# Kernel tuning notes

Measured on AMD Instinct MI355X. Metric: run time of the kernel, lower is better.

Reference implementation:

```python
"""One inference step of a hybrid decoder layer stack (Hymba-style parallel head groups).

Each layer: RMSNorm -> single combined input projection whose columns are partitioned
between two parallel head groups reading the same normalised input:
  A) Griffin RG-LRU recurrent group (12 heads x 128): gelu gate branch * RG-LRU(conv4(x_a))
  B) short gated convolution group (8 channel groups x 128): B * conv3(C * v)
Each group output gets a per-head RMSNorm; the outputs are concatenated and sent through
ONE output projection, added to the residual. Then RMSNorm -> gated MLP whose gate branch
passes a causal depthwise width-3 convolution before GeLU (ConvFFN), residual add.
A final RMSNorm closes the trunk. 16 learned meta tokens are prepended to prompt sequences.

Inputs:
  x_prompt        (BATCH, SEQ, D_MODEL)
  x_sample        (DEC_BATCH, DEC_SEQ, D_MODEL)
  state_lru_h     (DEPTH, DEC_BATCH, D_A)              RG-LRU hidden state
  state_lru_conv  (DEPTH, DEC_BATCH, CONV_A-1, D_A)    last 3 pre-conv rows of RG-LRU branch
  state_sconv     (DEPTH, DEC_BATCH, CONV_B-1, D_B)    last 2 rows of C*v (short-conv input)
  state_ffn_conv  (DEPTH, DEC_BATCH, CONV_F-1, D_FF)   last 2 up-projected gate rows of ConvFFN
  meta_tokens     (N_META, D_MODEL)
  per-layer weights stacked on a leading DEPTH axis, g_final (D_MODEL,)

Output tuple:
  y_prompt            (BATCH, SEQ, D_MODEL)
  y_sample            (DEC_BATCH, DEC_SEQ, D_MODEL)
  new_p_lru_h         (DEPTH, BATCH, D_A)
  new_p_lru_conv      (DEPTH, BATCH, CONV_A-1, D_A)
  new_p_sconv         (DEPTH, BATCH, CONV_B-1, D_B)
  new_p_ffn_conv      (DEPTH, BATCH, CONV_F-1, D_FF)
  new_s_lru_h         (DEPTH, DEC_BATCH, D_A)
  new_s_lru_conv      (DEPTH, DEC_BATCH, CONV_A-1, D_A)
  new_s_sconv         (DEPTH, DEC_BATCH, CONV_B-1, D_B)
  new_s_ffn_conv      (DEPTH, DEC_BATCH, CONV_F-1, D_FF)
"""
import jax, jax.numpy as jnp
from jax import lax

D_MODEL = 2048
BATCH = 4
SEQ = 2048
DEPTH = 1
DEC_BATCH = 128
DEC_SEQ = 8

N_META = 16
D_A = 1536
LRU_BLOCK = 128
N_LRU_BLOCKS = D_A // LRU_BLOCK
CONV_A = 4
LRU_C = 8.0
D_B = 1024
N_SC_GROUPS = 8
CONV_B = 3
D_MIX = D_A + D_B
D_IN = 2 * D_A + 3 * D_B
D_FF = 3 * D_MODEL
CONV_F = 3
EPS = 1e-6


def rmsnorm(x, g):
    xf = x.astype(jnp.float32)
    ms = jnp.mean(xf * xf, axis=-1, keepdims=True)
    return (xf * lax.rsqrt(ms + EPS) * g.astype(jnp.float32)).astype(x.dtype)


def group_rmsnorm(y, g, n_groups):
    shp = y.shape
    yf = y.astype(jnp.float32).reshape(shp[:-1] + (n_groups, shp[-1] // n_groups))
    ms = jnp.mean(yf * yf, axis=-1, keepdims=True)
    yn = (yf * lax.rsqrt(ms + EPS)).reshape(shp)
    return (yn * g.astype(jnp.float32)).astype(y.dtype)


def causal_dwconv(x, buf, w):
    width = w.shape[0]
    t_len = x.shape[1]
    xp = jnp.concatenate([buf.astype(x.dtype), x], axis=1)
    w = w.astype(x.dtype)
    y = xp[:, 0:t_len] * w[0]
    for k in range(1, width):
        y = y + xp[:, k:k + t_len] * w[k]
    return y, xp[:, t_len:]


def rg_lru(x, h0, w_gate_a, b_gate_a, w_gate_x, b_gate_x, lam):
    bsz, t_len, _ = x.shape
    xf = x.astype(jnp.float32)
    xb = xf.reshape(bsz, t_len, N_LRU_BLOCKS, LRU_BLOCK)
    r = jax.nn.sigmoid(jnp.einsum("btnk,nkj->btnj", xb, w_gate_a.astype(jnp.float32)).reshape(bsz, t_len, D_A)
                       + b_gate_a.astype(jnp.float32))
    i = jax.nn.sigmoid(jnp.einsum("btnk,nkj->btnj", xb, w_gate_x.astype(jnp.float32)).reshape(bsz, t_len, D_A)
                       + b_gate_x.astype(jnp.float32))
    log_a = -LRU_C * r * jax.nn.softplus(-lam.astype(jnp.float32))
    a = jnp.exp(log_a)
    u = jnp.sqrt(-jnp.expm1(2.0 * log_a)) * (i * xf)

    def step(h, au):
        a_t, u_t = au
        h = a_t * h + u_t
        return h, h

    h_last, hs = lax.scan(step, h0.astype(jnp.float32),
                          (jnp.swapaxes(a, 0, 1), jnp.swapaxes(u, 0, 1)))
    return jnp.swapaxes(hs, 0, 1), h_last


def hybrid_layer(x, st_h, st_rconv, st_sconv, st_fconv,
                 g_mix, w_in, conv_a_w, conv_a_b, w_gate_a, b_gate_a, w_gate_x, b_gate_x,
                 lru_lambda, conv_b_w, g_out_a, g_out_b, w_o, g_ffn, w_up, conv_f_w,
                 conv_f_b, w_down):
    xn = rmsnorm(x, g_mix)
    z = jnp.einsum("btd,de->bte", xn, w_in)
    xa, ga, gb, gc, vb = jnp.split(z, [D_A, 2 * D_A, 2 * D_A + D_B, 2 * D_A + 2 * D_B], axis=-1)
    xa_c, new_rconv = causal_dwconv(xa, st_rconv, conv_a_w)
    xa_c = xa_c + conv_a_b
    hs, new_h = rg_lru(xa_c, st_h, w_gate_a, b_gate_a, w_gate_x, b_gate_x, lru_lambda)
    y_a = jax.nn.gelu(ga) * hs.astype(x.dtype)
    u = gc * vb
    uc, new_sconv = causal_dwconv(u, st_sconv, conv_b_w)
    y_b = gb * uc
    y_mix = jnp.concatenate([group_rmsnorm(y_a, g_out_a, N_LRU_BLOCKS),
                             group_rmsnorm(y_b, g_out_b, N_SC_GROUPS)], axis=-1)
    x = x + jnp.einsum("bte,ed->btd", y_mix, w_o)
    xn2 = rmsnorm(x, g_ffn)
    up = jnp.einsum("btd,df->btf", xn2, w_up)
    gate, val = jnp.split(up, [D_FF], axis=-1)
    gate_c, new_fconv = causal_dwconv(gate, st_fconv, conv_f_w)
    hid = jax.nn.gelu(gate_c + conv_f_b) * val
    x = x + jnp.einsum("btf,fd->btd", hid, w_down)
    return x, new_h, new_rconv, new_sconv, new_fconv


def setup_inputs(seed: int = 0) -> dict:
    key = jax.random.key(seed)
    ks = jax.random.split(key, 32)
    f32 = jnp.float32
    L = DEPTH

    def nrm(k, shape, scale):
        return jax.random.normal(k, shape, f32) * scale

    a0 = jax.random.uniform(ks[15], (L, D_A), f32, 0.9, 0.999)
    return {
        "x_prompt": nrm(ks[0], (BATCH, SEQ, D_MODEL), 1.0),
        "x_sample": nrm(ks[1], (DEC_BATCH, DEC_SEQ, D_MODEL), 1.0),
        "state_lru_h": nrm(ks[2], (L, DEC_BATCH, D_A), 0.5),
        "state_lru_conv": nrm(ks[3], (L, DEC_BATCH, CONV_A - 1, D_A), 1.0),
        "state_sconv": nrm(ks[4], (L, DEC_BATCH, CONV_B - 1, D_B), 1.0),
        "state_ffn_conv": nrm(ks[5], (L, DEC_BATCH, CONV_F - 1, D_FF), 1.0),
        "meta_tokens": nrm(ks[6], (N_META, D_MODEL), 1.0),
        "g_mix": 1.0 + nrm(ks[7], (L, D_MODEL), 0.02),
        "w_in": nrm(ks[8], (L, D_MODEL, D_IN), D_MODEL ** -0.5),
        "conv_a_w": nrm(ks[9], (L, CONV_A, D_A), CONV_A ** -0.5),
        "conv_a_b": nrm(ks[10], (L, D_A), 0.02),
        "w_gate_a": nrm(ks[11], (L, N_LRU_BLOCKS, LRU_BLOCK, LRU_BLOCK), LRU_BLOCK ** -0.5),
        "b_gate_a": nrm(ks[12], (L, D_A), 0.02),
        "w_gate_x": nrm(ks[13], (L, N_LRU_BLOCKS, LRU_BLOCK, LRU_BLOCK), LRU_BLOCK ** -0.5),
        "b_gate_x": nrm(ks[14], (L, D_A), 0.02),
        "lru_lambda": jnp.log(a0) - jnp.log1p(-a0),
        "conv_b_w": nrm(ks[16], (L, CONV_B, D_B), CONV_B ** -0.5),
        "g_out_a": 1.0 + nrm(ks[17], (L, D_A), 0.02),
        "g_out_b": 1.0 + nrm(ks[18], (L, D_B), 0.02),
        "w_o": nrm(ks[19], (L, D_MIX, D_MODEL), D_MIX ** -0.5),
        "g_ffn": 1.0 + nrm(ks[20], (L, D_MODEL), 0.02),
        "w_up": nrm(ks[21], (L, D_MODEL, 2 * D_FF), D_MODEL ** -0.5),
        "conv_f_w": nrm(ks[22], (L, CONV_F, D_FF), CONV_F ** -0.5),
        "conv_f_b": nrm(ks[23], (L, D_FF), 0.02),
        "w_down": nrm(ks[24], (L, D_FF, D_MODEL), D_FF ** -0.5),
        "g_final": 1.0 + nrm(ks[25], (D_MODEL,), 0.02),
    }


def reference(x_prompt, x_sample, state_lru_h, state_lru_conv, state_sconv, state_ffn_conv,
              meta_tokens, g_mix, w_in, conv_a_w, conv_a_b, w_gate_a, b_gate_a, w_gate_x,
              b_gate_x, lru_lambda, conv_b_w, g_out_a, g_out_b, w_o, g_ffn, w_up, conv_f_w,
              conv_f_b, w_down, g_final):
    dt = x_prompt.dtype
    meta = jnp.broadcast_to(meta_tokens.astype(dt)[None], (BATCH, N_META, D_MODEL))
    xp = jnp.concatenate([meta, x_prompt], axis=1)
    xs = x_sample
    zero_h = jnp.zeros((BATCH, D_A), jnp.float32)
    zero_rconv = jnp.zeros((BATCH, CONV_A - 1, D_A), dt)
    zero_sconv = jnp.zeros((BATCH, CONV_B - 1, D_B), dt)
    zero_fconv = jnp.zeros((BATCH, CONV_F - 1, D_FF), dt)

    p_h, p_rc, p_sc, p_fc = [], [], [], []
    s_h, s_rc, s_sc, s_fc = [], [], [], []
    for l in range(DEPTH):
        lw = (g_mix[l], w_in[l], conv_a_w[l], conv_a_b[l], w_gate_a[l], b_gate_a[l],
              w_gate_x[l], b_gate_x[l], lru_lambda[l], conv_b_w[l], g_out_a[l], g_out_b[l],
              w_o[l], g_ffn[l], w_up[l], conv_f_w[l], conv_f_b[l], w_down[l])
        xp, h1, rc1, sc1, fc1 = hybrid_layer(xp, zero_h, zero_rconv, zero_sconv, zero_fconv, *lw)
        xs, h2, rc2, sc2, fc2 = hybrid_layer(xs, state_lru_h[l], state_lru_conv[l],
                                             state_sconv[l], state_ffn_conv[l], *lw)
        p_h.append(h1); p_rc.append(rc1); p_sc.append(sc1); p_fc.append(fc1)
        s_h.append(h2); s_rc.append(rc2); s_sc.append(sc2); s_fc.append(fc2)

    y_prompt = rmsnorm(xp, g_final)[:, N_META:]
    y_sample = rmsnorm(xs, g_final)
    return (y_prompt, y_sample,
            jnp.stack(p_h), jnp.stack(p_rc), jnp.stack(p_sc), jnp.stack(p_fc),
            jnp.stack(s_h), jnp.stack(s_rc), jnp.stack(s_sc), jnp.stack(s_fc))
```

## Files before the change

kernel.hip:

```cpp
#include <hip/hip_runtime.h>
#include <cstdio>

#ifndef MK_N_LAUNCHES
#define MK_N_LAUNCHES 1
#endif

#define LAS __attribute__((address_space(3)))
#define CAS __attribute__((address_space(4)))
typedef unsigned short bf16_t;
typedef short bf16x8 __attribute__((ext_vector_type(8)));
typedef float f32x4 __attribute__((ext_vector_type(4)));
typedef unsigned u32x4 __attribute__((ext_vector_type(4)));
typedef unsigned u32x2 __attribute__((ext_vector_type(2)));

constexpr int D = 2048, NMETA = 16, SEQ = 2048, TP = SEQ + NMETA, NB = 4, MPR = NB * TP;
constexpr int NS = 128, TS = 8, MSR = NS * TS, M = MPR + MSR;
constexpr int MP = 9472;
constexpr int DA = 1536, DB = 1024, DIN = 6144, DMIX = 2560, DFF = 6144, NH = 12;
constexpr float EPS = 1e-6f;
constexpr int NCH = 33;
constexpr size_t O_YP = 0, O_YS = O_YP + (size_t)NB * SEQ * D, O_PH = O_YS + (size_t)MSR * D, O_PRC = O_PH + NB * DA,
                 O_PSC = O_PRC + NB * 3 * DA, O_PFC = O_PSC + NB * 2 * DB, O_SH = O_PFC + NB * 2 * DFF, O_SRC = O_SH + NS * DA,
                 O_SSC = O_SRC + (size_t)NS * 3 * DA, O_SFC = O_SSC + (size_t)NS * 2 * DB, O_END = O_SFC + (size_t)NS * 2 * DFF;
constexpr size_t MiB = 1u << 20;
// ... 52 lines not shown
    int is_s, seq, t; row_decode(r, is_s, seq, t);
    if (is_s) return xs + (size_t)(r - MPR) * D;
    return t < NMETA ? meta + (size_t)t * D : xp + ((size_t)seq * SEQ + (t - NMETA)) * D;
}
__device__ __forceinline__ float* y_row_ptr(float* out, int r) {
    if (r >= M) return nullptr;
    int is_s, seq, t; row_decode(r, is_s, seq, t);
    if (is_s) return out + O_YS + (size_t)(r - MPR) * D;
    return t < NMETA ? nullptr : out + O_YP + ((size_t)seq * SEQ + (t - NMETA)) * D;
}

namespace pg8 {
constexpr int BM = 256, BK = 64, HALF = 128, HTB = HALF * BK * 2, STAGE_BYTES = 8 * HTB, NXCD = 8, WGM = 8;
__host__ __device__ __forceinline__ int lds_byte(int r, int c) { const int st = (r >> 4) * 2 + (c >> 5), rr = r & 15, cc = c & 31, ob = rr * 64 + cc * 2; return st * 1024 + (ob ^ (((ob >> 9) & 1) << 5)); }
__host__ __device__ __forceinline__ void stage_rc(int b, int& R, int& C) { const int st = b / 1024, sb = b % 1024, swz = sb ^ (((sb >> 9) & 1) << 5); R = (st >> 1) * 16 + swz / 64; C = (st & 1) * 32 + (swz % 64) / 2; }
struct Unit { int pm, pn, kb, nk, piece, lu; };
struct Gemm { const bf16_t* A; const bf16_t* Bt; int nM, nN, K; size_t a_tstep, a_hstep; };
struct StaticOrder {
    int nM, nN, nwg, G, c, nt, split, nfull, nleft, limit = 1 << 20, first = 0;
    __device__ __forceinline__ void init(int nM_, int nN_, int G_, int c_, int nt_, int split_) { nM = nM_; nN = nN_; nwg = nM * nN; G = G_; c = c_; nt = nt_; nfull = (nwg / G) * G; nleft = nwg - nfull;
        split = (split_ > 1 && nleft > 0 && nleft * split_ <= G && (nt / split_) * split_ == nt && ((nt / split_) & 1) == 0) ? split_ : 1; }
    __device__ __forceinline__ void map(int L, Unit& u) const {
        int wgid = L; { const int q = nwg / NXCD, r = nwg % NXCD, xcd = wgid % NXCD, off = wgid / NXCD; wgid = (xcd < r ? xcd * (q + 1) : r * (q + 1) + (xcd - r) * q) + off; }
        const int nig = WGM * nN, gid = wgid / nig, rem = wgid - gid * nig, fm = gid * WGM, glast = nM % WGM;
        if (nM - fm >= WGM || glast == 0) { u.pm = fm + (rem & (WGM - 1)); u.pn = rem / WGM; }
        else { u.pm = fm + rem % glast; u.pn = rem / glast; }
    }
    __device__ __forceinline__ bool next(int i, Unit& u) const {
        u.kb = 0; u.nk = nt; u.piece = -1; u.lu = 0;
        i += first; if (i >= limit) return false;
        const long L = (long)i * G + c;
        if (L < nfull || split == 1) { if (L >= nwg) return false; map((int)L, u); return true; }
        if (L >= nfull + G || c >= nleft * split) return false;
        u.lu = c % nleft; u.piece = c / nleft; u.nk = nt / split; u.kb = u.piece * u.nk; map(nfull + u.lu, u); return true;
    }
};

template <int P, int A, int Mi>
__device__ __forceinline__ void reduce_rowgroup(f32x4 (&acc)[2][2][4][2], const float* slab0, int tid) {
    const float* sp = slab0 + (size_t)((A * 4 + Mi) * 4) * 8192 + tid * 4;
#pragma unroll
    for (int b = 0; b < 2; ++b)
#pragma unroll
        for (int n = 0; n < 2; ++n) {
// ... 182 lines not shown
                        u32x4 w; w.x = cvt_pk_bf16(v0[0], v0[1]); w.y = cvt_pk_bf16(v0[2], v0[3]); w.z = cvt_pk_bf16(v1[0], v1[1]); w.w = cvt_pk_bf16(v1[2], v1[3]);
                        *(u32x4*)(z + (size_t)r * DIN + col0 + bj * 128) = w;
                        if (so) { *(f32x4*)(so + col0 + bj * 128) = v0; *(f32x4*)(so + col0 + bj * 128 + 4) = v1; }
                    }
                }
            }
    }
};
struct EpiX1 {
    static constexpr bool SPLIT = true;
    const float *xp, *xs, *meta; float* out; bf16_t* x1b; float* ssq;
    __device__ __forceinline__ void operator()(const Acc& acc, const pg8::Unit& u, int wr, int wc, int fr, int fq, unsigned gmask = 0xffu) const {
        asm volatile("" : "+v"(fr), "+v"(fq));
        const int col0 = u.pn * 256 + wc * 32 + 8 * fq;
#pragma unroll
        for (int ai = 0; ai < 2; ++ai)
#pragma unroll
            for (int m = 0; m < 4; ++m) {
                if (!((gmask >> (ai * 4 + m)) & 1u)) continue;
                const int r = u.pm * 256 + ai * 128 + wr * 64 + m * 16 + fr;
                const bool valid = r < M;
                const float* xr = x_row_ptr(xp, xs, meta, valid ? r : 0);
                float* yd = y_row_ptr(out, r);
                float ss = 0.f;
#pragma unroll
                for (int bj = 0; bj < 2; ++bj) {
                    const int c = col0 + bj * 128;
                    const f32x4 v0 = acc[ai][bj][m][0] + *(const f32x4*)(xr + c), v1 = acc[ai][bj][m][1] + *(const f32x4*)(xr + c + 4);
                    ss += (v0[0] * v0[0] + v0[1] * v0[1]) + (v0[2] * v0[2] + v0[3] * v0[3]) + (v1[0] * v1[0] + v1[1] * v1[1]) + (v1[2] * v1[2] + v1[3] * v1[3]);
                    if (yd) { *(f32x4*)(yd + c) = v0; *(f32x4*)(yd + c + 4) = v1; }
                    if (valid) { u32x4 w; w.x = cvt_pk_bf16(v0[0], v0[1]); w.y = cvt_pk_bf16(v0[2], v0[3]); w.z = cvt_pk_bf16(v1[0], v1[1]); w.w = cvt_pk_bf16(v1[2], v1[3]);
                        *(u32x4*)(x1b + (size_t)r * D + c) = w; }
                }
                ss += __shfl_xor(ss, 16); ss += __shfl_xor(ss, 32);
                if (valid && fq == 0) ssq[(size_t)r * 32 + u.pn * 4 + wc] = ss;
            }
    }
};
struct EpiOut {
    static constexpr bool SPLIT = true;
    float* out;
    __device__ __forceinline__ void operator()(const Acc& acc, const pg8::Unit& u, int wr, int wc, int fr, int fq, unsigned gmask = 0xffu) const {
        asm volatile("" : "+v"(fr), "+v"(fq));
        const int col0 = u.pn * 256 + wc * 32 + 8 * fq;
#pragma unroll
        for (int ai = 0; ai < 2; ++ai)
#pragma unroll
            for (int m = 0; m < 4; ++m) {
                if (!((gmask >> (ai * 4 + m)) & 1u)) continue;
                const int r = u.pm * 256 + ai * 128 + wr * 64 + m * 16 + fr;
                float* yd = y_row_ptr(out, r);
                if (yd) {
#pragma unroll
                    for (int bj = 0; bj < 2; ++bj) {
                        const int c = col0 + bj * 128;
                        const f32x4 v0 = acc[ai][bj][m][0] + *(const f32x4*)(yd + c), v1 = acc[ai][bj][m][1] + *(const f32x4*)(yd + c + 4);
                        *(f32x4*)(yd + c) = v0; *(f32x4*)(yd + c + 4) = v1;
                    }
                }
            }
    }
};
struct EpiFFN {
    static constexpr bool SPLIT = false;
    const float *ssq, *cw, *cb, *st_fc; bf16_t* hid; float* out;
    __device__ __forceinline__ void operator()(Acc& acc, const pg8::Unit& u, int wr, int wc, int fr, int fq) const {
        asm volatile("" : "+v"(fr), "+v"(fq));
        const int gbase = 252 * u.pm - 2 + 126 * wr;
        const int f0 = 128 * u.pn + 32 * wc + 8 * fq;
#pragma unroll
        for (int ai = 0; ai < 2; ++ai)
#pragma unroll
            for (int m = 0; m < 4; ++m) {
                int r = gbase + 64 * ai + 16 * m + fr; r = r < 0 ? 0 : (r >= M ? M - 1 : r);
                const float* sp = ssq + (size_t)r * 32 + 8 * fq;
                const f32x4 a = *(const f32x4*)sp, b = *(const f32x4*)(sp + 4);
                float s = ((a[0] + a[1]) + (a[2] + a[3])) + ((b[0] + b[1]) + (b[2] + b[3]));
                s += __shfl_xor(s, 16); s += __shfl_xor(s, 32);
                const float rs = __builtin_amdgcn_rsqf(s * (1.0f / D) + EPS);
#pragma unroll
                for (int bj = 0; bj < 2; ++bj)
#pragma unroll
                    for (int n = 0; n < 2; ++n) acc[ai][bj][m][n] *= rs;
                if (m & 1) __builtin_amdgcn_sched_barrier(0);
            }
        const f32x4 w0a = *(const f32x4*)(cw + f0), w0b = *(const f32x4*)(cw + f0 + 4);
        const f32x4 w1a = *(const f32x4*)(cw + DFF + f0), w1b = *(const f32x4*)(cw + DFF + f0 + 4);
        const f32x4 w2a = *(const f32x4*)(cw + 2 * DFF + f0), w2b = *(const f32x4*)(cw + 2 * DFF + f0 + 4);
        const f32x4 bba = *(const f32x4*)(cb + f0), bbb = *(const f32x4*)(cb + f0 + 4);
#pragma unroll
        for (int ai = 0; ai < 2; ++ai)
#pragma unroll
            for (int m = 0; m < 4; ++m) {
                const int j = 64 * ai + 16 * m + fr, r = gbase + j;
                const bool valid = (j >= 2) && (r < M);
                const f32x4 c0 = acc[ai][0][m][0], c1 = acc[ai][0][m][1];
                const int pai = (m == 0) ? (ai == 0 ? 0 : ai - 1) : ai, pm_ = (m == 0) ? (ai == 0 ? 0 : 3) : m - 1;
                const f32x4 q0 = acc[pai][0][pm_][0], q1 = acc[pai][0][pm_][1];
                f32x4 p1a, p1b, p2a, p2b;
#pragma unroll
                for (int e = 0; e < 4; ++e) {
                    p1a[e] = dppf<0x111>(dppf<0x121>(0.f, q0[e]), c0[e]); p1b[e] = dppf<0x111>(dppf<0x121>(0.f, q1[e]), c1[e]);
                    p2a[e] = dppf<0x112>(dppf<0x122>(0.f, q0[e]), c0[e]); p2b[e] = dppf<0x112>(dppf<0x122>(0.f, q1[e]), c1[e]);
                }
                int is_s, seq, t; row_decode(valid ? r : 0, is_s, seq, t);
                if (valid && t < 2) {
                    f32x4 s0a = (f32x4){0.f, 0.f, 0.f, 0.f}, s0b = s0a, s1a = s0a, s1b = s0a;
                    if (is_s) { const float* sp = st_fc + (size_t)seq * 2 * DFF + f0; s0a = *(const f32x4*)sp; s0b = *(const f32x4*)(sp + 4); s1a = *(const f32x4*)(sp + DFF); s1b = *(const f32x4*)(sp + DFF + 4); }
                    if (t == 0) { p1a = s1a; p1b = s1b; p2a = s0a; p2b = s0b; } else { p2a = s1a; p2b = s1b; }
                }
                const f32x4 ga = w0a * p2a + w1a * p1a + w2a * c0 + bba, gb = w0b * p2b + w1b * p1b + w2b * c1 + bbb;
                const f32x4 va = acc[ai][1][m][0], vb = acc[ai][1][m][1];
                if (valid) {
                    u32x4 w;
                    w.x = cvt_pk_bf16(gelu_tanh(ga[0]) * va[0], gelu_tanh(ga[1]) * va[1]); w.y = cvt_pk_bf16(gelu_tanh(ga[2]) * va[2], gelu_tanh(ga[3]) * va[3]);
                    w.z = cvt_pk_bf16(gelu_tanh(gb[0]) * vb[0], gelu_tanh(gb[1]) * vb[1]); w.w = cvt_pk_bf16(gelu_tanh(gb[2]) * vb[2], gelu_tanh(gb[3]) * vb[3]);
                    *(u32x4*)(hid + (size_t)r * DFF + f0) = w;
                    const int T = is_s ? TS : TP;
                    if (t >= T - 2) { float* so = out + (is_s ? O_SFC : O_PFC) + ((size_t)seq * 2 + (t - (T - 2))) * DFF + f0; *(f32x4*)so = c0; *(f32x4*)(so + 4) = c1; }
                }
                __builtin_amdgcn_sched_barrier(0);
            }
    }
};

__device__ __forceinline__ int invperm32(int q) { return 16 * ((q >> 2) & 1) + 4 * (q >> 3) + (q & 3); }
__device__ __forceinline__ void p0_transpose_item(const float* W, int K, int N, const float* kscale, bf16_t* WT, int mode, LAS float* scr, int item, int lane) {
    const int nblk = N / 32, kb = item / nblk, nb = item % nblk, k0 = 64 * kb, n0 = 32 * nb;
    float v[32];
    const float* src = W + (size_t)(k0 + (lane >> 5)) * N + n0 + (lane & 31);
#pragma unroll
    for (int i = 0; i < 32; ++i) v[i] = src[(size_t)(2 * i) * N];
#pragma unroll
    for (int i = 0; i < 32; ++i) scr[(2 * i + (lane >> 5)) * 33 + (lane & 31)] = v[i];
    asm volatile("s_waitcnt lgkmcnt(0)" ::: "memory");
    int rbase = n0;
// ... 35 lines not shown
      for (int m = gw; m < M; m += NGW) {
          const f32x4* xr = (const f32x4*)x_row_ptr(p.x_prompt, p.x_sample, p.meta, m) + lane;
          f32x4 v[8]; float s = 0.f;
#pragma unroll
          for (int j = 0; j < 8; ++j) { v[j] = xr[64 * j]; s += (v[j][0] * v[j][0] + v[j][1] * v[j][1]) + (v[j][2] * v[j][2] + v[j][3] * v[j][3]); }
          s = wave_sum(s);
          if (lane == 0) rstd1[m] = __builtin_amdgcn_rsqf(s * (1.0f / D) + EPS);
          u32x2* o = (u32x2*)(xb + (size_t)m * D) + lane;
#pragma unroll
          for (int j = 0; j < 8; ++j) { u32x2 w; w.x = cvt_pk_bf16(v[j][0], v[j][1]); w.y = cvt_pk_bf16(v[j][2], v[j][3]); o[64 * j] = w; }
      } }
}

__device__ __forceinline__ void branch_b(PRef p, int G) {
    const bf16_t* z = (const bf16_t*)(p.ws + WS_Z); bf16_t* ym = (bf16_t*)(p.ws + WS_YM);
    const int total = M * 128;
    for (int idx = blockIdx.x * 512 + opaque_tid(); idx < total; idx += G * 512) {
        const int m = idx >> 7, g = idx & 127, ch = 8 * g;
        int is_s, seq, t; row_decode(m, is_s, seq, t);
        float u[3][8];
#pragma unroll
        for (int k = 0; k < 3; ++k) {
            const int tt = t - 2 + k;
            if (tt >= 0) {
                float a[8], b[8];
                unpack8(*(const u32x4*)(z + (size_t)(m - 2 + k) * DIN + 4096 + ch), a); unpack8(*(const u32x4*)(z + (size_t)(m - 2 + k) * DIN + 5120 + ch), b);
#pragma unroll
                for (int e = 0; e < 8; ++e) u[k][e] = a[e] * b[e];
            } else if (is_s) {
                const float* sp = p.st_sc + ((size_t)seq * 2 + (tt + 2)) * DB + ch; const f32x4 a = *(const f32x4*)sp, b = *(const f32x4*)(sp + 4);
#pragma unroll
                for (int e = 0; e < 4; ++e) { u[k][e] = a[e]; u[k][4 + e] = b[e]; }
            } else {
#pragma unroll
                for (int e = 0; e < 8; ++e) u[k][e] = 0.f;
            }
        }
        float gb[8]; unpack8(*(const u32x4*)(z + (size_t)m * DIN + 3072 + ch), gb);
        float y[8]; float ss = 0.f;
#pragma unroll
        for (int e = 0; e < 8; ++e) {
            const float uc = p.conv_b_w[ch + e] * u[0][e] + p.conv_b_w[DB + ch + e] * u[1][e] + p.conv_b_w[2 * DB + ch + e] * u[2][e];
            y[e] = gb[e] * uc; ss += y[e] * y[e];
        }
        ss = sum16(ss);
        const float rn = __builtin_amdgcn_rsqf(ss * (1.0f / 128.0f) + EPS);
#pragma unroll
        for (int e = 0; e < 8; ++e) y[e] = y[e] * rn * p.g_out_b[ch + e];
        *(u32x4*)(ym + (size_t)m * DMIX + DA + ch) = pack8(y);
        const int T = is_s ? TS : TP;
        if (t >= T - 2) { float* so = p.out + (is_s ? O_SSC : O_PSC) + ((size_t)seq * 2 + (t - (T - 2))) * DB + ch;
            *(f32x4*)so = (f32x4){u[2][0], u[2][1], u[2][2], u[2][3]}; *(f32x4*)(so + 4) = (f32x4){u[2][4], u[2][5], u[2][6], u[2][7]}; }
    }
}

constexpr int LW_STRIDE = 272, L_WA = 0, L_WX = 128 * LW_STRIDE, L_CT = 2 * 128 * LW_STRIDE, L_LRU_END = L_CT + 9 * 128 * 4;
static_assert(L_LRU_END <= 131072, "mixer LDS");
constexpr int LRU_WG_PER_HEAD = 19, LRU_NSEG = 33, LRU_PITEMS = NB * LRU_NSEG, LRU_SITEMS = MSR / 64;
static_assert(LRU_WG_PER_HEAD * 8 >= LRU_PITEMS + LRU_SITEMS, "waves per head");

template <int CTRL, int BANK> __device__ __forceinline__ float dppfb(float old, float src) {
    return __builtin_bit_cast(float, __builtin_amdgcn_update_dpp(__builtin_bit_cast(int, old), __builtin_bit_cast(int, src), CTRL, 0xF, BANK, false));
}
__device__ __forceinline__ float bcast15(float x, int lane) {
    return __builtin_bit_cast(float, __builtin_amdgcn_ds_bpermute(((lane & 48) | 15) << 2, __builtin_bit_cast(int, x)));
}
__device__ __forceinline__ void scan16(float& P, float& S) {
// ... 42 lines not shown
#pragma unroll
                    for (int ks = 0; ks < 4; ++ks) {
                        const f32x4 P0 = *(const f32x4*)(tp + 32 * ks), P1 = *(const f32x4*)(tp + 32 * ks + 4), S0 = *(const f32x4*)(tp + DA + 32 * ks), S1 = *(const f32x4*)(tp + DA + 32 * ks + 4);
#pragma unroll
                        for (int e = 0; e < 8; ++e) {
                            float P = have ? (e < 4 ? P0[e & 3] : P1[e & 3]) : 1.f, S = have ? (e < 4 ? S0[e & 3] : S1[e & 3]) : 0.f;
                            scan16(P, S);
                            const float Pc = bcast15(P, lane), Sc = bcast15(S, lane);
                            hin[ks][e] = __builtin_fmaf(Pc, hin[ks][e], Sc);
                        }
                    }
                }
            }
        }
    }
#pragma unroll 1
    for (int blk = 0; blk < nblk; ++blk) {
        const int r = r0 + 16 * blk + fr;
        const int t8 = fr & 7, sq = (r - MPR) >> 3;
        u32x4 x4[4], g4[4];
#pragma unroll
        for (int ks = 0; ks < 4; ++ks) { x4[ks] = *(const u32x4*)(z + (size_t)r * DIN + gch + 32 * ks); if constexpr (PASS == 2) g4[ks] = *(const u32x4*)(z + (size_t)r * DIN + DA + gch + 32 * ks); }
        float xc[4][8];
        bf16x8 bfrag[4];
#pragma unroll
        for (int ks = 0; ks < 4; ++ks) {
            float xf[8]; unpack8(x4[ks], xf);
            const f32x4 w0a = *(const LAS f32x4*)(CT + 0 * 128 + 32 * ks), w0b = *(const LAS f32x4*)(CT + 0 * 128 + 32 * ks + 4);
            const f32x4 w1a = *(const LAS f32x4*)(CT + 1 * 128 + 32 * ks), w1b = *(const LAS f32x4*)(CT + 1 * 128 + 32 * ks + 4);
            const f32x4 w2a = *(const LAS f32x4*)(CT + 2 * 128 + 32 * ks), w2b = *(const LAS f32x4*)(CT + 2 * 128 + 32 * ks + 4);
            const f32x4 w3a = *(const LAS f32x4*)(CT + 3 * 128 + 32 * ks), w3b = *(const LAS f32x4*)(CT + 3 * 128 + 32 * ks + 4);
            const f32x4 cba = *(const LAS f32x4*)(CT + 4 * 128 + 32 * ks), cbb = *(const LAS f32x4*)(CT + 4 * 128 + 32 * ks + 4);
            if constexpr (IS_S) {
                const float* sp = p.st_rc + (size_t)sq * 3 * DA + gch + 32 * ks;
                const f32x4 b0a = *(const f32x4*)sp, b0b = *(const f32x4*)(sp + 4), b1a = *(const f32x4*)(sp + DA), b1b = *(const f32x4*)(sp + DA + 4), b2a = *(const f32x4*)(sp + 2 * DA), b2b = *(const f32x4*)(sp + 2 * DA + 4);
#pragma unroll
                for (int e = 0; e < 8; ++e) {
// ... 103 lines not shown
            for (int i = tid; i < 2 * 128 * 16; i += 512) { const int g = i >> 11, row = (i >> 4) & 127, c16 = i & 15;
                *(LAS u32x4*)(lds + g * L_WX + row * LW_STRIDE + c16 * 16) = *(const u32x4*)(wg + (((size_t)g * NH + n) * 128 + row) * 128 + c16 * 8); }
            LAS float* CTw = (LAS float*)(lds + L_CT);
            for (int i = tid; i < 9 * 128; i += 512) { const int k = i >> 7, c = i & 127, ch = n * 128 + c;
                float vv;
                if (k < 4) vv = p.conv_a_w[k * DA + ch]; else if (k == 4) vv = p.conv_a_b[ch]; else if (k == 5) vv = p.b_gate_a[ch]; else if (k == 6) vv = p.b_gate_x[ch];
                else if (k == 7) vv = log1pf(__expf(-p.lam[ch])); else vv = p.g_out_a[ch];
                CTw[i] = vv; }
        }
        __syncthreads();
        const int wi = (v % LRU_WG_PER_HEAD) * 8 + wave;
        if (wi < LRU_PITEMS) lru_wave_item<PASS, false>(p, lds, n, wi / LRU_NSEG, wi % LRU_NSEG);
        else if (PASS == 2 && wi < LRU_PITEMS + LRU_SITEMS) lru_wave_item<PASS, true>(p, lds, n, wi - LRU_PITEMS, 0);
    }
    if (G == 256 && (int)blockIdx.x >= MIX_IDLE_WG0) convert_items(p, lds, ((int)blockIdx.x - MIX_IDLE_WG0) * 8 + wave, (G - MIX_IDLE_WG0) * 8, PASS == 1 ? IT_S1 : IT_S2, PASS == 1 ? IT_S2 : IT_S3);
    if (PASS == 1) branch_b(p, G);
}

__device__ __forceinline__ void final_phase(PRef p, int G, float* probe_dst = nullptr) {
    const int tid_ = opaque_tid(), lane = tid_ & 63, gw = blockIdx.x * 8 + (tid_ >> 6), NGW = G * 8;
    f32x4 gf[8];
#pragma unroll
    for (int j = 0; j < 8; ++j) gf[j] = ((const f32x4*)p.g_final)[lane + 64 * j];
    for (int r = gw; r < NB * SEQ + MSR; r += NGW) {
        f32x4* yr = (f32x4*)(p.out + (size_t)r * D) + lane;
        f32x4 v[8]; float s = 0.f;
#pragma unroll
        for (int j = 0; j < 8; ++j) { v[j] = yr[64 * j]; s += (v[j][0] * v[j][0] + v[j][1] * v[j][1]) + (v[j][2] * v[j][2] + v[j][3] * v[j][3]); }
        s = wave_sum(s);
        const float rs = __builtin_amdgcn_rsqf(s * (1.0f / D) + EPS);
        f32x4* yo = probe_dst ? (f32x4*)(probe_dst + (size_t)r * D) + lane : yr;
// ... 52 lines not shown
            const unsigned tg = og / nx;
            if (og + 1u == (tg + 1u) * nx) xb_add(&bar[XB_TOPGEN], 1u);
            else XB_SPIN(xb_ld(&bar[XB_TOPGEN]) == tg, bar);
            __builtin_amdgcn_fence(__ATOMIC_ACQUIRE, "agent");
            xb_add(&bar[XB_XGEN(b.x)], 1u);
            asm volatile("s_waitcnt vmcnt(0)" ::: "memory");
        } else {
            XB_SPIN(xb_ld(&bar[XB_XGEN(b.x)]) == gen, bar);
            __builtin_amdgcn_fence(__ATOMIC_ACQUIRE, "agent");
            asm volatile("s_waitcnt vmcnt(0)" ::: "memory");
        }
    }
    __syncthreads();
}

constexpr int LDS_BYTES = 132096;
constexpr int N_PHASES = 8;
__global__ void __launch_bounds__(512, 2) hymba_fwd(Params p) {
    extern __shared__ __attribute__((aligned(16))) unsigned char lds_raw[];
    LAS unsigned char* lds = (LAS unsigned char*)lds_raw;
    constexpr int G = GRID;
    if ((int)gridDim.x != GRID) return;
    const CAS Params* kp = (const CAS Params*)__builtin_amdgcn_kernarg_segment_ptr();
#define P_HERE (*({ const CAS Params* q_ = kp; asm volatile("" : "+s"(q_)); q_; }))
    unsigned char* ws = p.ws;
    volatile LAS unsigned* misc = (volatile LAS unsigned*)(lds + 131072);
    if (threadIdx.x < 8) misc[threadIdx.x] = 0u;
    __syncthreads();
    XcdBarrier bar = xcd_barrier_post((unsigned*)ws, misc);
    const int lo = p.ph_lo, hi = p.ph_hi;
#ifndef PH_MASK
#define PH_MASK 0xff
#endif
#define IN(k) (((PH_MASK >> (k)) & 1) && lo <= (k) && (k) < hi)
#define SEAM(k) do { if (IN(k) && IN((k) + 1)) xcd_barrier(bar); } while (0)
#ifndef REP_MASK
#define REP_MASK 0x00
#endif
#define REPEAT(k) for (int rep_ = 0; rep_ < ((((REP_MASK) >> (k)) & 1) ? 2 : 1); ++rep_, (rep_ < ((((REP_MASK) >> (k)) & 1) ? 2 : 1) ? xcd_barrier(bar) : (void)0))
    if (IN(0)) REPEAT(0) phase0(P_HERE, lds, G);
    SEAM(0);
    if (IN(1)) REPEAT(1) {
        pg8::Gemm g{(const bf16_t*)(ws + WS_XB) + (size_t)16 * D, (const bf16_t*)(ws + WS_WIN), MP / 256, DIN / 256, D, (size_t)256 * D * 2, (size_t)128 * D * 2};
        pg8::StaticOrder S; S.init(g.nM, g.nN, G, (int)blockIdx.x, D / 64, 1);
        PRef q = P_HERE; EpiZ E{(const float*)(ws + WS_RS1), (bf16_t*)(ws + WS_Z), q.out};
        pg8::gemm_phase<EpiZ, false, true, true>(lds, g, S, E, nullptr, nullptr);
        if ((int)blockIdx.x >= P1_TAIL_WG0 && G == 256) convert_items(P_HERE, lds, ((int)blockIdx.x - P1_TAIL_WG0) * 8 + (opaque_tid() >> 6), (G - P1_TAIL_WG0) * 8, IT_O, IT_S1);
        else if (G != 256) convert_items(P_HERE, lds, (int)blockIdx.x * 8 + (opaque_tid() >> 6), G * 8, IT_O, IT_S3);
    }
    SEAM(1);
    if (IN(2)) REPEAT(2) mixer_phase<1>(P_HERE, lds, G);
    SEAM(2);
    if (IN(3)) REPEAT(3) mixer_phase<2>(P_HERE, lds, G);
    SEAM(3);
    if (IN(4)) REPEAT(4) {
        pg8::Gemm g{(const bf16_t*)(ws + WS_YM), (const bf16_t*)(ws + WS_WO), MP / 256, D / 256, DMIX, (size_t)256 * DMIX * 2, (size_t)128 * DMIX * 2};
        pg8::StaticOrder S; S.init(g.nM, g.nN, G, (int)blockIdx.x, DMIX / 64, P4_SPLIT);
        PRef q = P_HERE; EpiX1 E{q.x_prompt, q.x_sample, q.meta, q.out, (bf16_t*)(ws + WS_XB) + (size_t)16 * D, (float*)(ws + WS_SSQ)};
        pg8::gemm_phase<EpiX1, false, true, true>(lds, g, S, E, (float*)(ws + WS_Z), (unsigned*)ws + CW_TK4);
        if ((int)blockIdx.x >= P4_TAIL_WG0 && G == 256) convert_items(P_HERE, lds, ((int)blockIdx.x - P4_TAIL_WG0) * 8 + (opaque_tid() >> 6), (G - P4_TAIL_WG0) * 8, IT_S3, IT_G);
        else if (G != 256) convert_items(P_HERE, lds, (int)blockIdx.x * 8 + (opaque_tid() >> 6), G * 8, IT_S3, IT_G);
    }
    SEAM(4);
    if (IN(5)) REPEAT(5) {
        pg8::Gemm g{(const bf16_t*)(ws + WS_XB) + (size_t)14 * D, (const bf16_t*)(ws + WS_WUP), 37, 2 * DFF / 256, D, (size_t)252 * D * 2, (size_t)64 * D * 2};
        pg8::StaticOrder S; S.init(g.nM, g.nN, G, (int)blockIdx.x, D / 64, 1);
        PRef q = P_HERE; EpiFFN E{(const float*)(ws + WS_SSQ), q.conv_f_w, q.conv_f_b, q.st_fc, (bf16_t*)(ws + WS_Z), q.out};
        if ((REP_MASK >> 10) & 1) { pg8::gemm_phase<EpiFFN, true, true, true>(lds, g, S, E, nullptr, nullptr, true); xcd_barrier(bar); }
        pg8::gemm_phase<EpiFFN, true, true, true>(lds, g, S, E, nullptr, nullptr);
    }
    SEAM(5);
    if (IN(6)) {
        pg8::Gemm g{(const bf16_t*)(ws + WS_Z), (const bf16_t*)(ws + WS_WDN), MP / 256, D / 256, DFF, (size_t)256 * DFF * 2, (size_t)128 * DFF * 2};
        pg8::StaticOrder S; S.init(g.nM, g.nN, G, (int)blockIdx.x, DFF / 64, P6_SPLIT);
        PRef q = P_HERE; EpiOut E{q.out};
        if ((REP_MASK >> 6) & 1) { pg8::gemm_phase<EpiOut, false, true, true>(lds, g, S, E, (float*)(ws + WS_WIN), (unsigned*)ws + CW_TK6, true); xcd_barrier(bar); }
        if ((REP_MASK >> 9) & 1) { pg8::StaticOrder S3; S3.init(g.nM, g.nN, G, (int)blockIdx.x, DFF / 64, P6_SPLIT); S3.first = 1; EpiOut E3{(float*)(ws + WS_END)};
            pg8::gemm_phase<EpiOut, false, true, true>(lds, g, S3, E3, (float*)(ws + WS_WIN), (unsigned*)ws + CW_TK6 + 64 * 64); xcd_barrier(bar); }
        if ((REP_MASK >> 8) & 1) { pg8::StaticOrder S2; S2.init(g.nM, g.nN, G, (int)blockIdx.x, DFF / 64, 1); S2.limit = 1; EpiOut E2{(float*)(ws + WS_END)};
            pg8::gemm_phase<EpiOut, false, true, true>(lds, g, S2, E2, nullptr, nullptr); xcd_barrier(bar); }
        pg8::gemm_phase<EpiOut, false, true, true>(lds, g, S, E, (float*)(ws + WS_WIN), (unsigned*)ws + CW_TK6);
    }
    SEAM(6);
// ... 31 lines not shown
```

Before: 1.165 ms.

## Prefetch residual loads, precompute FFN rstd table in LDS, batch short-conv rows

Several independent epilogue and mixer changes. The X1 and Out GEMM epilogues now load all residual rows for a row group before using them, so global load latency overlaps. The FFN epilogue reads per-row RMS scales from an LDS table built before the GEMM, replacing per-tile ssq reads and shuffles, and it skips the state loads for prompt-only tiles. branch_b now processes 4 rows per thread and reuses the conv window loads across them. The LRU pass software-prefetches the next block's inputs. LDS usage grows and register pressure rises.

```diff
diff --git a/kernel.hip b/kernel.hip
--- a/kernel.hip
+++ b/kernel.hip
@@ -1,6 +1,9 @@
 #include <hip/hip_runtime.h>
 #include <cstdio>
 
+#ifndef REP_MASK
+#define REP_MASK 0x00
+#endif
 #ifndef MK_N_LAUNCHES
 #define MK_N_LAUNCHES 1
 #endif
@@ -90,7 +93,7 @@
 constexpr int BM = 256, BK = 64, HALF = 128, HTB = HALF * BK * 2, STAGE_BYTES = 8 * HTB, NXCD = 8, WGM = 8;
 __host__ __device__ __forceinline__ int lds_byte(int r, int c) { const int st = (r >> 4) * 2 + (c >> 5), rr = r & 15, cc = c & 31, ob = rr * 64 + cc * 2; return st * 1024 + (ob ^ (((ob >> 9) & 1) << 5)); }
 __host__ __device__ __forceinline__ void stage_rc(int b, int& R, int& C) { const int st = b / 1024, sb = b % 1024, swz = sb ^ (((sb >> 9) & 1) << 5); R = (st >> 1) * 16 + swz / 64; C = (st & 1) * 32 + (swz % 64) / 2; }
-struct Unit { int pm, pn, kb, nk, piece, lu; };
+struct Unit { int pm, pn, kb, nk, piece, lu, idx; };
 struct Gemm { const bf16_t* A; const bf16_t* Bt; int nM, nN, K; size_t a_tstep, a_hstep; };
 struct StaticOrder {
     int nM, nN, nwg, G, c, nt, split, nfull, nleft, limit = 1 << 20, first = 0;
@@ -103,7 +106,7 @@
         else { u.pm = fm + rem % glast; u.pn = rem / glast; }
     }
     __device__ __forceinline__ bool next(int i, Unit& u) const {
-        u.kb = 0; u.nk = nt; u.piece = -1; u.lu = 0;
+        u.kb = 0; u.nk = nt; u.piece = -1; u.lu = 0; u.idx = i;
         i += first; if (i >= limit) return false;
         const long L = (long)i * G + c;
         if (L < nfull || split == 1) { if (L >= nwg) return false; map((int)L, u); return true; }
@@ -316,19 +319,27 @@
         asm volatile("" : "+v"(fr), "+v"(fq));
         const int col0 = u.pn * 256 + wc * 32 + 8 * fq;
 #pragma unroll
-        for (int ai = 0; ai < 2; ++ai)
+        for (int ai = 0; ai < 2; ++ai) {
+            if (!((gmask >> (ai * 4)) & 0xfu)) continue;
+            f32x4 xv[4][2][2];
+#pragma unroll
+            for (int m = 0; m < 4; ++m) {
+                const int r = u.pm * 256 + ai * 128 + wr * 64 + m * 16 + fr;
+                const float* xr = x_row_ptr(xp, xs, meta, r < M ? r : 0) + col0;
+#pragma unroll
+                for (int bj = 0; bj < 2; ++bj) { xv[m][bj][0] = *(const f32x4*)(xr + bj * 128); xv[m][bj][1] = *(const f32x4*)(xr + bj * 128 + 4); }
+            }
 #pragma unroll
             for (int m = 0; m < 4; ++m) {
                 if (!((gmask >> (ai * 4 + m)) & 1u)) continue;
                 const int r = u.pm * 256 + ai * 128 + wr * 64 + m * 16 + fr;
                 const bool valid = r < M;
-                const float* xr = x_row_ptr(xp, xs, meta, valid ? r : 0);
                 float* yd = y_row_ptr(out, r);
                 float ss = 0.f;
 #pragma unroll
                 for (int bj = 0; bj < 2; ++bj) {
                     const int c = col0 + bj * 128;
-                    const f32x4 v0 = acc[ai][bj][m][0] + *(const f32x4*)(xr + c), v1 = acc[ai][bj][m][1] + *(const f32x4*)(xr + c + 4);
+                    const f32x4 v0 = acc[ai][bj][m][0] + xv[m][bj][0], v1 = acc[ai][bj][m][1] + xv[m][bj][1];
                     ss += (v0[0] * v0[0] + v0[1] * v0[1]) + (v0[2] * v0[2] + v0[3] * v0[3]) + (v1[0] * v1[0] + v1[1] * v1[1]) + (v1[2] * v1[2] + v1[3] * v1[3]);
                     if (yd) { *(f32x4*)(yd + c) = v0; *(f32x4*)(yd + c + 4) = v1; }
                     if (valid) { u32x4 w; w.x = cvt_pk_bf16(v0[0], v0[1]); w.y = cvt_pk_bf16(v0[2], v0[3]); w.z = cvt_pk_bf16(v1[0], v1[1]); w.w = cvt_pk_bf16(v1[2], v1[3]);
@@ -337,6 +348,7 @@
                 ss += __shfl_xor(ss, 16); ss += __shfl_xor(ss, 32);
                 if (valid && fq == 0) ssq[(size_t)r * 32 + u.pn * 4 + wc] = ss;
             }
+        }
     }
 };
 struct EpiOut {
@@ -346,7 +358,16 @@
         asm volatile("" : "+v"(fr), "+v"(fq));
         const int col0 = u.pn * 256 + wc * 32 + 8 * fq;
 #pragma unroll
-        for (int ai = 0; ai < 2; ++ai)
+        for (int ai = 0; ai < 2; ++ai) {
+            if (!((gmask >> (ai * 4)) & 0xfu)) continue;
+            f32x4 xv[4][2][2];
+#pragma unroll
+            for (int m = 0; m < 4; ++m) {
+                const int r = u.pm * 256 + ai * 128 + wr * 64 + m * 16 + fr;
+                const float* yd = y_row_ptr(out, r); const float* ys = (yd ? yd : out) + col0;
+#pragma unroll
+                for (int bj = 0; bj < 2; ++bj) { xv[m][bj][0] = *(const f32x4*)(ys + bj * 128); xv[m][bj][1] = *(const f32x4*)(ys + bj * 128 + 4); }
+            }
 #pragma unroll
             for (int m = 0; m < 4; ++m) {
                 if (!((gmask >> (ai * 4 + m)) & 1u)) continue;
@@ -356,40 +377,36 @@
 #pragma unroll
                     for (int bj = 0; bj < 2; ++bj) {
                         const int c = col0 + bj * 128;
-                        const f32x4 v0 = acc[ai][bj][m][0] + *(const f32x4*)(yd + c), v1 = acc[ai][bj][m][1] + *(const f32x4*)(yd + c + 4);
-                        *(f32x4*)(yd + c) = v0; *(f32x4*)(yd + c + 4) = v1;
+                        *(f32x4*)(yd + c) = acc[ai][bj][m][0] + xv[m][bj][0]; *(f32x4*)(yd + c + 4) = acc[ai][bj][m][1] + xv[m][bj][1];
                     }
                 }
             }
+        }
     }
 };
 struct EpiFFN {
     static constexpr bool SPLIT = false;
-    const float *ssq, *cw, *cb, *st_fc; bf16_t* hid; float* out;
+    const float *cw, *cb, *st_fc; bf16_t* hid; float* out; const LAS float* rstab;
     __device__ __forceinline__ void operator()(Acc& acc, const pg8::Unit& u, int wr, int wc, int fr, int fq) const {
         asm volatile("" : "+v"(fr), "+v"(fq));
         const int gbase = 252 * u.pm - 2 + 126 * wr;
         const int f0 = 128 * u.pn + 32 * wc + 8 * fq;
-#pragma unroll
-        for (int ai = 0; ai < 2; ++ai)
-#pragma unroll
-            for (int m = 0; m < 4; ++m) {
-                int r = gbase + 64 * ai + 16 * m + fr; r = r < 0 ? 0 : (r >= M ? M - 1 : r);
-                const float* sp = ssq + (size_t)r * 32 + 8 * fq;
-                const f32x4 a = *(const f32x4*)sp, b = *(const f32x4*)(sp + 4);
-                float s = ((a[0] + a[1]) + (a[2] + a[3])) + ((b[0] + b[1]) + (b[2] + b[3]));
-                s += __shfl_xor(s, 16); s += __shfl_xor(s, 32);
-                const float rs = __builtin_amdgcn_rsqf(s * (1.0f / D) + EPS);
-#pragma unroll
-                for (int bj = 0; bj < 2; ++bj)
-#pragma unroll
-                    for (int n = 0; n < 2; ++n) acc[ai][bj][m][n] *= rs;
-                if (m & 1) __builtin_amdgcn_sched_barrier(0);
-            }
         const f32x4 w0a = *(const f32x4*)(cw + f0), w0b = *(const f32x4*)(cw + f0 + 4);
         const f32x4 w1a = *(const f32x4*)(cw + DFF + f0), w1b = *(const f32x4*)(cw + DFF + f0 + 4);
         const f32x4 w2a = *(const f32x4*)(cw + 2 * DFF + f0), w2b = *(const f32x4*)(cw + 2 * DFF + f0 + 4);
         const f32x4 bba = *(const f32x4*)(cb + f0), bbb = *(const f32x4*)(cb + f0 + 4);
+        const LAS float* rt = rstab + u.idx * 256 + wr * 128 + fr;
+#pragma unroll
+        for (int ai = 0; ai < 2; ++ai)
+#pragma unroll
+            for (int m = 0; m < 4; ++m) {
+                const float rs = rt[64 * ai + 16 * m];
+#pragma unroll
+                for (int bj = 0; bj < 2; ++bj)
+#pragma unroll
+                    for (int n = 0; n < 2; ++n) acc[ai][bj][m][n] *= rs;
+            }
+        const bool has_samples = 252 * u.pm + 252 > MPR;
 #pragma unroll
         for (int ai = 0; ai < 2; ++ai)
 #pragma unroll
@@ -406,7 +423,11 @@
                     p2a[e] = dppf<0x112>(dppf<0x122>(0.f, q0[e]), c0[e]); p2b[e] = dppf<0x112>(dppf<0x122>(0.f, q1[e]), c1[e]);
                 }
                 int is_s, seq, t; row_decode(valid ? r : 0, is_s, seq, t);
-                if (valid && t < 2) {
+                if (!has_samples) {
+                    const f32x4 zz = (f32x4){0.f, 0.f, 0.f, 0.f};
+                    if (t == 0) { p1a = zz; p1b = zz; }
+                    if (t < 2) { p2a = zz; p2b = zz; }
+                } else if (valid && t < 2) {
                     f32x4 s0a = (f32x4){0.f, 0.f, 0.f, 0.f}, s0b = s0a, s1a = s0a, s1b = s0a;
                     if (is_s) { const float* sp = st_fc + (size_t)seq * 2 * DFF + f0; s0a = *(const f32x4*)sp; s0b = *(const f32x4*)(sp + 4); s1a = *(const f32x4*)(sp + DFF); s1b = *(const f32x4*)(sp + DFF + 4); }
                     if (t == 0) { p1a = s1a; p1b = s1b; p2a = s0a; p2b = s0b; } else { p2a = s1a; p2b = s1b; }
@@ -421,7 +442,37 @@
                     const int T = is_s ? TS : TP;
                     if (t >= T - 2) { float* so = out + (is_s ? O_SFC : O_PFC) + ((size_t)seq * 2 + (t - (T - 2))) * DFF + f0; *(f32x4*)so = c0; *(f32x4*)(so + 4) = c1; }
                 }
-                __builtin_amdgcn_sched_barrier(0);
+                if (m & 1) __builtin_amdgcn_sched_barrier(0);
+            }
+    }
+};
+__device__ __forceinline__ void ffn_rstd_table(const float* ssq, LAS float* tab, const pg8::StaticOrder& S) {
+    const int tid = opaque_tid(), q = tid >> 1, half = tid & 1;
+    pg8::Unit u;
+    for (int i = 0; S.next(i, u); ++i) {
+        int r = 252 * u.pm - 2 + 126 * (q >> 7) + (q & 127); r = r < 0 ? 0 : (r >= M ? M - 1 : r);
+        const float* sp = ssq + (size_t)r * 32 + 16 * half;
+        const f32x4 a = *(const f32x4*)sp, b = *(const f32x4*)(sp + 4), c = *(const f32x4*)(sp + 8), d = *(const f32x4*)(sp + 12);
+        float sm = (((a[0] + a[1]) + (a[2] + a[3])) + ((b[0] + b[1]) + (b[2] + b[3]))) + (((c[0] + c[1]) + (c[2] + c[3])) + ((d[0] + d[1]) + (d[2] + d[3])));
+        sm += __shfl_xor(sm, 1);
+        if (half == 0) tab[i * 256 + q] = __builtin_amdgcn_rsqf(sm * (1.0f / D) + EPS);
+    }
+}
+
+struct EpiProbe {
+    static constexpr bool SPLIT = false;
+    bf16_t* hid;
+    __device__ __forceinline__ void operator()(const Acc& acc, const pg8::Unit& u, int wr, int wc, int fr, int fq) const {
+        asm volatile("" : "+v"(fr), "+v"(fq));
+        const int gbase = 252 * u.pm - 2 + 126 * wr, f0 = 128 * u.pn + 32 * wc + 8 * fq;
+#pragma unroll
+        for (int ai = 0; ai < 2; ++ai)
+#pragma unroll
+            for (int m = 0; m < 4; ++m) {
+                const int j = 64 * ai + 16 * m + fr, r = gbase + j;
+                if (j >= 2 && r < M) { const f32x4 a = acc[ai][0][m][0] + acc[ai][1][m][0], b = acc[ai][0][m][1] + acc[ai][1][m][1];
+                    u32x4 w; w.x = cvt_pk_bf16(a[0], a[1]); w.y = cvt_pk_bf16(a[2], a[3]); w.z = cvt_pk_bf16(b[0], b[1]); w.w = cvt_pk_bf16(b[2], b[3]);
+                    *(u32x4*)(hid + (size_t)r * DFF + f0) = w; }
             }
     }
 };
@@ -487,43 +538,55 @@
 
 __device__ __forceinline__ void branch_b(PRef p, int G) {
     const bf16_t* z = (const bf16_t*)(p.ws + WS_Z); bf16_t* ym = (bf16_t*)(p.ws + WS_YM);
-    const int total = M * 128;
+    const int total = (M / 4) * 128;
     for (int idx = blockIdx.x * 512 + opaque_tid(); idx < total; idx += G * 512) {
-        const int m = idx >> 7, g = idx & 127, ch = 8 * g;
-        int is_s, seq, t; row_decode(m, is_s, seq, t);
-        float u[3][8];
-#pragma unroll
-        for (int k = 0; k < 3; ++k) {
-            const int tt = t - 2 + k;
-            if (tt >= 0) {
-                float a[8], b[8];
-                unpack8(*(const u32x4*)(z + (size_t)(m - 2 + k) * DIN + 4096 + ch), a); unpack8(*(const u32x4*)(z + (size_t)(m - 2 + k) * DIN + 5120 + ch), b);
-#pragma unroll
-                for (int e = 0; e < 8; ++e) u[k][e] = a[e] * b[e];
-            } else if (is_s) {
-                const float* sp = p.st_sc + ((size_t)seq * 2 + (tt + 2)) * DB + ch; const f32x4 a = *(const f32x4*)sp, b = *(const f32x4*)(sp + 4);
+        const int m0 = (idx >> 7) * 4, g = idx & 127, ch = 8 * g;
+        int is_s, seq, t0; row_decode(m0, is_s, seq, t0);
+        u32x4 rc[6], rv[6], rg[4];
+#pragma unroll
+        for (int k = 0; k < 6; ++k) {
+            const int mm = (t0 - 2 + k >= 0) ? m0 - 2 + k : m0;
+            rc[k] = *(const u32x4*)(z + (size_t)mm * DIN + 4096 + ch); rv[k] = *(const u32x4*)(z + (size_t)mm * DIN + 5120 + ch);
+        }
+#pragma unroll
+        for (int k = 0; k < 4; ++k) rg[k] = *(const u32x4*)(z + (size_t)(m0 + k) * DIN + 3072 + ch);
+        const f32x4 w0a = *(const f32x4*)(p.conv_b_w + ch), w0b = *(const f32x4*)(p.conv_b_w + ch + 4), w1a = *(const f32x4*)(p.conv_b_w + DB + ch), w1b = *(const f32x4*)(p.conv_b_w + DB + ch + 4),
+                    w2a = *(const f32x4*)(p.conv_b_w + 2 * DB + ch), w2b = *(const f32x4*)(p.conv_b_w + 2 * DB + ch + 4), goa = *(const f32x4*)(p.g_out_b + ch), gob = *(const f32x4*)(p.g_out_b + ch + 4);
+        float u[6][8];
+#pragma unroll
+        for (int k = 0; k < 6; ++k) {
+            float a[8], b[8]; unpack8(rc[k], a); unpack8(rv[k], b);
+#pragma unroll
+            for (int e = 0; e < 8; ++e) u[k][e] = a[e] * b[e];
+        }
+        if (t0 == 0) {
+#pragma unroll
+            for (int k = 0; k < 2; ++k) {
+                f32x4 a = (f32x4){0.f, 0.f, 0.f, 0.f}, b = a;
+                if (is_s) { const float* sp = p.st_sc + ((size_t)seq * 2 + k) * DB + ch; a = *(const f32x4*)sp; b = *(const f32x4*)(sp + 4); }
 #pragma unroll
                 for (int e = 0; e < 4; ++e) { u[k][e] = a[e]; u[k][4 + e] = b[e]; }
-            } else {
-#pragma unroll
-                for (int e = 0; e < 8; ++e) u[k][e] = 0.f;
-            }
-        }
-        float gb[8]; unpack8(*(const u32x4*)(z + (size_t)m * DIN + 3072 + ch), gb);
-        float y[8]; float ss = 0.f;
-#pragma unroll
-        for (int e = 0; e < 8; ++e) {
-            const float uc = p.conv_b_w[ch + e] * u[0][e] + p.conv_b_w[DB + ch + e] * u[1][e] + p.conv_b_w[2 * DB + ch + e] * u[2][e];
-            y[e] = gb[e] * uc; ss += y[e] * y[e];
-        }
-        ss = sum16(ss);
-        const float rn = __builtin_amdgcn_rsqf(ss * (1.0f / 128.0f) + EPS);
-#pragma unroll
-        for (int e = 0; e < 8; ++e) y[e] = y[e] * rn * p.g_out_b[ch + e];
-        *(u32x4*)(ym + (size_t)m * DMIX + DA + ch) = pack8(y);
+            }
+        }
         const int T = is_s ? TS : TP;
-        if (t >= T - 2) { float* so = p.out + (is_s ? O_SSC : O_PSC) + ((size_t)seq * 2 + (t - (T - 2))) * DB + ch;
-            *(f32x4*)so = (f32x4){u[2][0], u[2][1], u[2][2], u[2][3]}; *(f32x4*)(so + 4) = (f32x4){u[2][4], u[2][5], u[2][6], u[2][7]}; }
+#pragma unroll
+        for (int k = 0; k < 4; ++k) {
+            float gb[8]; unpack8(rg[k], gb);
+            float y[8]; float ss = 0.f;
+#pragma unroll
+            for (int e = 0; e < 8; ++e) {
+                const float uc = (e < 4 ? w0a[e & 3] : w0b[e & 3]) * u[k][e] + (e < 4 ? w1a[e & 3] : w1b[e & 3]) * u[k + 1][e] + (e < 4 ? w2a[e & 3] : w2b[e & 3]) * u[k + 2][e];
+                y[e] = gb[e] * uc; ss += y[e] * y[e];
+            }
+            ss = sum16(ss);
+            const float rn = __builtin_amdgcn_rsqf(ss * (1.0f / 128.0f) + EPS);
+#pragma unroll
+            for (int e = 0; e < 8; ++e) y[e] = y[e] * rn * (e < 4 ? goa[e & 3] : gob[e & 3]);
+            *(u32x4*)(ym + (size_t)(m0 + k) * DMIX + DA + ch) = pack8(y);
+            const int t = t0 + k;
+            if (t >= T - 2) { float* so = p.out + (is_s ? O_SSC : O_PSC) + ((size_t)seq * 2 + (t - (T - 2))) * DB + ch;
+                *(f32x4*)so = (f32x4){u[k + 2][0], u[k + 2][1], u[k + 2][2], u[k + 2][3]}; *(f32x4*)(so + 4) = (f32x4){u[k + 2][4], u[k + 2][5], u[k + 2][6], u[k + 2][7]}; }
+        }
     }
 }
 
@@ -596,13 +659,19 @@
             }
         }
     }
+    u32x4 xnext[4];
+#pragma unroll
+    for (int ks = 0; ks < 4; ++ks) xnext[ks] = *(const u32x4*)(z + (size_t)(r0 + fr) * DIN + gch + 32 * ks);
 #pragma unroll 1
     for (int blk = 0; blk < nblk; ++blk) {
         const int r = r0 + 16 * blk + fr;
         const int t8 = fr & 7, sq = (r - MPR) >> 3;
         u32x4 x4[4], g4[4];
 #pragma unroll
-        for (int ks = 0; ks < 4; ++ks) { x4[ks] = *(const u32x4*)(z + (size_t)r * DIN + gch + 32 * ks); if constexpr (PASS == 2) g4[ks] = *(const u32x4*)(z + (size_t)r * DIN + DA + gch + 32 * ks); }
+        for (int ks = 0; ks < 4; ++ks) { x4[ks] = xnext[ks]; if constexpr (PASS == 2) g4[ks] = *(const u32x4*)(z + (size_t)r * DIN + DA + gch + 32 * ks); }
+        { const int rn_ = (blk + 1 < nblk) ? r + 16 : r;
+#pragma unroll
+          for (int ks = 0; ks < 4; ++ks) xnext[ks] = *(const u32x4*)(z + (size_t)rn_ * DIN + gch + 32 * ks); }
         float xc[4][8];
         bf16x8 bfrag[4];
 #pragma unroll
@@ -736,7 +805,7 @@
         else if (PASS == 2 && wi < LRU_PITEMS + LRU_SITEMS) lru_wave_item<PASS, true>(p, lds, n, wi - LRU_PITEMS, 0);
     }
     if (G == 256 && (int)blockIdx.x >= MIX_IDLE_WG0) convert_items(p, lds, ((int)blockIdx.x - MIX_IDLE_WG0) * 8 + wave, (G - MIX_IDLE_WG0) * 8, PASS == 1 ? IT_S1 : IT_S2, PASS == 1 ? IT_S2 : IT_S3);
-    if (PASS == 1) branch_b(p, G);
+    if (PASS == 1) { branch_b(p, G); if ((REP_MASK >> 11) & 1) branch_b(p, G); }
 }
 
 __device__ __forceinline__ void final_phase(PRef p, int G, float* probe_dst = nullptr) {
@@ -819,7 +888,7 @@
     __syncthreads();
 }
 
-constexpr int LDS_BYTES = 132096;
+constexpr int LDS_BYTES = 131072 + 1024 + 8 * 1024;
 constexpr int N_PHASES = 8;
 __global__ void __launch_bounds__(512, 2) hymba_fwd(Params p) {
     extern __shared__ __attribute__((aligned(16))) unsigned char lds_raw[];
@@ -839,9 +908,6 @@
 #endif
 #define IN(k) (((PH_MASK >> (k)) & 1) && lo <= (k) && (k) < hi)
 #define SEAM(k) do { if (IN(k) && IN((k) + 1)) xcd_barrier(bar); } while (0)
-#ifndef REP_MASK
-#define REP_MASK 0x00
-#endif
 #define REPEAT(k) for (int rep_ = 0; rep_ < ((((REP_MASK) >> (k)) & 1) ? 2 : 1); ++rep_, (rep_ < ((((REP_MASK) >> (k)) & 1) ? 2 : 1) ? xcd_barrier(bar) : (void)0))
     if (IN(0)) REPEAT(0) phase0(P_HERE, lds, G);
     SEAM(0);
@@ -870,8 +936,10 @@
     if (IN(5)) REPEAT(5) {
         pg8::Gemm g{(const bf16_t*)(ws + WS_XB) + (size_t)14 * D, (const bf16_t*)(ws + WS_WUP), 37, 2 * DFF / 256, D, (size_t)252 * D * 2, (size_t)64 * D * 2};
         pg8::StaticOrder S; S.init(g.nM, g.nN, G, (int)blockIdx.x, D / 64, 1);
-        PRef q = P_HERE; EpiFFN E{(const float*)(ws + WS_SSQ), q.conv_f_w, q.conv_f_b, q.st_fc, (bf16_t*)(ws + WS_Z), q.out};
-        if ((REP_MASK >> 10) & 1) { pg8::gemm_phase<EpiFFN, true, true, true>(lds, g, S, E, nullptr, nullptr, true); xcd_barrier(bar); }
+        LAS float* rstab = (LAS float*)(lds + 131072 + 1024);
+        ffn_rstd_table((const float*)(ws + WS_SSQ), rstab, S); __syncthreads();
+        PRef q = P_HERE; EpiFFN E{q.conv_f_w, q.conv_f_b, q.st_fc, (bf16_t*)(ws + WS_Z), q.out, rstab};
+        if ((REP_MASK >> 10) & 1) { EpiProbe Ep{(bf16_t*)(ws + WS_Z)}; pg8::gemm_phase<EpiProbe, true, true, true>(lds, g, S, Ep, nullptr, nullptr); xcd_barrier(bar); }
         pg8::gemm_phase<EpiFFN, true, true, true>(lds, g, S, E, nullptr, nullptr);
     }
     SEAM(5);
```

New measurement: 1.137 ms. 2.4% less time.
